# Kernel optimization log

Measured on AMD Instinct MI355X. Metric: run time of the kernel, lower is better.

Reference implementation:

```python
import math
import jax
import jax.numpy as jnp
from jax import lax

D_MODEL = 1024
BATCH = 2
SEQ = 16384
DEPTH = 2

GRID_W = 64
CTX_LEN = 256
EPS = 1e-6
N_MOD = 6

POOL_GROUPS = 4
POOL_GDIM = D_MODEL // 16
POOL_DIM = POOL_GROUPS * POOL_GDIM
POOL_WINDOWS = (2, 4, 8, 16)

SSD_HEADS = 4
SSD_HEAD_DIM = 64
SSD_INNER = SSD_HEADS * SSD_HEAD_DIM
SSD_GROUPS = 2
SSD_STATE = 64
SSD_CONV = 5
SSD_CHUNK = 128
SSD_DIRS = 2
SSD_XBC = SSD_INNER + 2 * SSD_GROUPS * SSD_STATE
SSD_PROJ = SSD_INNER + SSD_XBC + SSD_DIRS * SSD_HEADS

ATTN_HEADS = 4
ATTN_KV_HEADS = 2
HEAD_DIM = 128
ATTN_REP = ATTN_HEADS // ATTN_KV_HEADS
ATTN_DIM = ATTN_HEADS * HEAD_DIM
KV_DIM = ATTN_KV_HEADS * HEAD_DIM
ATTN_PROJ = ATTN_DIM + 2 * KV_DIM
Q_BLOCK = 128
ROPE_THETA = 10000.0

D_MIX = POOL_DIM + SSD_INNER + ATTN_DIM
D_IN = POOL_DIM + SSD_PROJ + ATTN_PROJ
D_FF = -(-(8 * D_MODEL) // (3 * 256)) * 256


def rmsnorm(x, w):
    xf = x.astype(jnp.float32)
    xf = xf * lax.rsqrt(jnp.mean(xf * xf, axis=-1, keepdims=True) + EPS)
    return xf.astype(x.dtype) * w


def modulation(cond, w_mod, b_mod):
    m = jax.nn.silu(cond) @ w_mod + b_mod
    return [t[:, None, :] for t in jnp.split(m, N_MOD, axis=-1)]


def adaln(h, w, shift, scale):
    return rmsnorm(h, w) * (1 + scale) + shift


def centred_mean_minus_self(u, w):
    L = u.shape[1]
    cs = jnp.cumsum(u.astype(jnp.float32), axis=1)
    cs = jnp.concatenate([jnp.zeros_like(cs[:, :1]), cs], axis=1)
    t = jnp.arange(L)
    lo = jnp.clip(t - w // 2, 0, L)
    hi = jnp.clip(t - w // 2 + w, 0, L)
    cnt = (hi - lo).astype(jnp.float32)[None, :, None]
    mean = (jnp.take(cs, hi, axis=1) - jnp.take(cs, lo, axis=1)) / cnt
    return mean.astype(u.dtype) - u


def pool_mixer(u, pool_w, pool_scale):
    Bsz, L, _ = u.shape
    ug = u.reshape(Bsz, L, POOL_GROUPS, POOL_GDIM)
    pooled = jnp.stack([centred_mean_minus_self(ug[:, :, g], w) for g, w in enumerate(POOL_WINDOWS)], axis=2)
    out = jnp.einsum('blgc,gcd->blgd', pooled, pool_w).reshape(Bsz, L, POOL_DIM)
    return out * pool_scale


def dwconv_centred(u, w, b):
    pad = w.shape[0] // 2
    out = lax.conv_general_dilated(u, w[:, None, :].astype(u.dtype), window_strides=(1,),
                                   padding=[(pad, pad)], dimension_numbers=('NWC', 'WIO', 'NWC'),
                                   feature_group_count=u.shape[-1])
    return out + b


def ssd_prep(u, conv_w, conv_b):
    Bsz, L, _ = u.shape
    z = u[..., :SSD_INNER]
    xbc = jax.nn.silu(dwconv_centred(u[..., SSD_INNER:SSD_INNER + SSD_XBC], conv_w, conv_b))
    xh = xbc[..., :SSD_INNER].reshape(Bsz, L, SSD_HEADS, SSD_HEAD_DIM)
    bc = xbc[..., SSD_INNER:].reshape(Bsz, L, 2, SSD_GROUPS, SSD_STATE)
    rep = SSD_HEADS // SSD_GROUPS
    Bm = jnp.repeat(bc[:, :, 0], rep, axis=2)
    Cm = jnp.repeat(bc[:, :, 1], rep, axis=2)
    dt_raw = u[..., SSD_INNER + SSD_XBC:].reshape(Bsz, L, SSD_DIRS, SSD_HEADS)
    return z, xh, Bm, Cm, dt_raw


def segsum(a):
    T = a.shape[-1]
    cs = jnp.cumsum(a, axis=-1)
    diff = cs[..., :, None] - cs[..., None, :]
    mask = jnp.tril(jnp.ones((T, T), dtype=bool))
    return jnp.where(mask, diff, -jnp.inf)


def ssd_scan(xh, dt, A, Bm, Cm, h0, with_output):
    Bsz, L, H, P = xh.shape
    N = Bm.shape[-1]
    nc = L // SSD_CHUNK
    x = (xh * dt[..., None]).reshape(Bsz, nc, SSD_CHUNK, H, P)
    a = (dt * A).reshape(Bsz, nc, SSD_CHUNK, H).transpose(0, 3, 1, 2)
    Bc = Bm.reshape(Bsz, nc, SSD_CHUNK, H, N)
    Cc = Cm.reshape(Bsz, nc, SSD_CHUNK, H, N)
    a_cs = jnp.cumsum(a, axis=-1)
    decay_states = jnp.exp(a_cs[..., -1:] - a_cs)
    states = jnp.einsum('bclhn,bhcl,bclhp->bchpn', Bc, decay_states, x)
    states = jnp.concatenate([h0[:, None].astype(states.dtype), states], axis=1)
    chunk_decay = jnp.exp(segsum(jnp.pad(a_cs[..., -1], ((0, 0), (0, 0), (1, 0)))))
    new_states = jnp.einsum('bhzc,bchpn->bzhpn', chunk_decay, states)
    prev_states, final = new_states[:, :-1], new_states[:, -1]
    if not with_output:
        return None, final
    Lmat = jnp.exp(segsum(a))
    scores = jnp.einsum('bclhn,bcshn->bhcls', Cc, Bc) * Lmat
    y_diag = jnp.einsum('bhcls,bcshp->bclhp', scores, x)
    y_off = jnp.einsum('bclhn,bchpn,bhcl->bclhp', Cc, prev_states, jnp.exp(a_cs))
    return (y_diag + y_off).reshape(Bsz, L, H, P), final


def gated_rmsnorm(y, z, w):
    Bsz, L = y.shape[:2]
    g = (y.reshape(Bsz, L, SSD_INNER) * jax.nn.silu(z.astype(jnp.float32))).reshape(Bsz, L, SSD_GROUPS, -1)
    g = g * lax.rsqrt(jnp.mean(g * g, axis=-1, keepdims=True) + EPS)
    return g.reshape(Bsz, L, SSD_INNER).astype(z.dtype) * w


def ssd_bidirectional(pc, px, dt_bias, a_log, d_skip, ssd_norm_w, need_ctx):
    zc, xc, Bc, Cc, dtc = pc
    zx, xx, Bx, Cx, dtx = px
    Bsz = xx.shape[0]
    y_x = jnp.zeros(xx.shape, jnp.float32)
    y_c = jnp.zeros(xc.shape, jnp.float32)
    for d in range(SSD_DIRS):
        flip = (lambda t: jnp.flip(t, axis=1)) if d == 1 else (lambda t: t)
        A = -jnp.exp(a_log[d].astype(jnp.float32))
        dt_c = jax.nn.softplus(dtc[:, :, d].astype(jnp.float32) + dt_bias[d])
        dt_x = jax.nn.softplus(dtx[:, :, d].astype(jnp.float32) + dt_bias[d])
        h0 = jnp.zeros((Bsz, SSD_HEADS, SSD_HEAD_DIM, SSD_STATE), jnp.float32)
        yc_d, hc = ssd_scan(flip(xc), flip(dt_c), A, flip(Bc), flip(Cc), h0, need_ctx)
        yx_d, _ = ssd_scan(flip(xx), flip(dt_x), A, flip(Bx), flip(Cx), hc, True)
        y_x = y_x + flip(yx_d) + d_skip[d][:, None] * xx
        if need_ctx:
            y_c = y_c + flip(yc_d) + d_skip[d][:, None] * xc
    out_x = gated_rmsnorm(y_x, zx, ssd_norm_w)
    out_c = gated_rmsnorm(y_c, zc, ssd_norm_w) if need_ctx else None
    return out_c, out_x


def axial_rope_tables(L):
    rows = L // GRID_W
    row_ids = jnp.repeat(jnp.arange(rows, dtype=jnp.float32), GRID_W)
    col_ids = jnp.tile(jnp.arange(GRID_W, dtype=jnp.float32), rows)
    axis_dim = HEAD_DIM // 2
    inv_freq = ROPE_THETA ** (-jnp.arange(0, axis_dim, 2, dtype=jnp.float32) / axis_dim)
    ang_r = row_ids[:, None] * inv_freq[None, :]
    ang_c = col_ids[:, None] * inv_freq[None, :]
    return jnp.cos(ang_r), jnp.sin(ang_r), jnp.cos(ang_c), jnp.sin(ang_c)


def rope_half(x, cos, sin):
    m = x.shape[-1] // 2
    x1, x2 = x[..., :m], x[..., m:]
    cos = cos[:, None, :].astype(x.dtype)
    sin = sin[:, None, :].astype(x.dtype)
    return jnp.concatenate([x1 * cos - x2 * sin, x1 * sin + x2 * cos], axis=-1)


def apply_axial_rope(x, tables):
    cr, sr, cc, sc = tables
    h = HEAD_DIM // 2
    return jnp.concatenate([rope_half(x[..., :h], cr, sr), rope_half(x[..., h:], cc, sc)], axis=-1)


def attn_split(u, q_norm_w, k_norm_w):
    Bsz, L, _ = u.shape
    q = rmsnorm(u[..., :ATTN_DIM].reshape(Bsz, L, ATTN_HEADS, HEAD_DIM), q_norm_w)
    k = rmsnorm(u[..., ATTN_DIM:ATTN_DIM + KV_DIM].reshape(Bsz, L, ATTN_KV_HEADS, HEAD_DIM), k_norm_w)
    v = u[..., ATTN_DIM + KV_DIM:].reshape(Bsz, L, ATTN_KV_HEADS, HEAD_DIM)
    return q, k, v


def gqa_attend(qblk, k, v):
    s = jnp.einsum('bqgrd,bkgd->bgrqk', qblk, k).astype(jnp.float32) * (HEAD_DIM ** -0.5)
    p = jax.nn.softmax(s, axis=-1).astype(v.dtype)
    return jnp.einsum('bgrqk,bkgd->bqgrd', p, v)


def latent_attention(q, k_all, v_all):
    Bsz, L = q.shape[:2]
    nb = L // Q_BLOCK
    qb = q.reshape(Bsz, nb, Q_BLOCK, ATTN_KV_HEADS, ATTN_REP, HEAD_DIM).transpose(1, 0, 2, 3, 4, 5)
    out = lax.map(lambda qblk: gqa_attend(qblk, k_all, v_all), qb)
    return out.transpose(1, 0, 2, 3, 4, 5).reshape(Bsz, L, ATTN_DIM)


def context_attention(q, k, v):
    Bsz, L = q.shape[:2]
    qg = q.reshape(Bsz, L, ATTN_KV_HEADS, ATTN_REP, HEAD_DIM)
    return gqa_attend(qg, k, v).reshape(Bsz, L, ATTN_DIM)


def swiglu(h, w1, w3, w2):
    return (jax.nn.silu(h @ w1) * (h @ w3)) @ w2


def hybrid_layer(xs, cs, c, c_ctx, norm1_w, norm2_w, w_mod, b_mod, w_in, pool_w, pool_scale,
                 conv_w, conv_b, dt_bias, a_log, d_skip, ssd_norm_w, q_norm_w, k_norm_w,
                 w_out, w1, w3, w2, rope, need_ctx):
    sh1x, sc1x, g1x, sh2x, sc2x, g2x = modulation(c, w_mod, b_mod)
    sh1c, sc1c, g1c, sh2c, sc2c, g2c = modulation(c_ctx[None, :], w_mod, b_mod)
    ux = adaln(xs, norm1_w, sh1x, sc1x) @ w_in
    uc = adaln(cs, norm1_w, sh1c, sc1c) @ w_in
    o_ssd, o_att = POOL_DIM, POOL_DIM + SSD_PROJ

    pool_x = pool_mixer(ux[..., :o_ssd], pool_w, pool_scale)
    ssd_c, ssd_x = ssd_bidirectional(ssd_prep(uc[..., o_ssd:o_att], conv_w, conv_b),
                                     ssd_prep(ux[..., o_ssd:o_att], conv_w, conv_b),
                                     dt_bias, a_log, d_skip, ssd_norm_w, need_ctx)
    qx, kx, vx = attn_split(ux[..., o_att:], q_norm_w, k_norm_w)
    qc, kc, vc = attn_split(uc[..., o_att:], q_norm_w, k_norm_w)
    qx = apply_axial_rope(qx, rope)
    kx = apply_axial_rope(kx, rope)
    attn_x = latent_attention(qx, jnp.concatenate([kc, kx], axis=1), jnp.concatenate([vc, vx], axis=1))

    mix_x = jnp.concatenate([pool_x, ssd_x.astype(xs.dtype), attn_x], axis=-1) @ w_out
    xs = xs + g1x * mix_x
    xs = xs + g2x * swiglu(adaln(xs, norm2_w, sh2x, sc2x), w1, w3, w2)

    if need_ctx:
        pool_c = pool_mixer(uc[..., :o_ssd], pool_w, pool_scale)
        attn_c = context_attention(qc, kc, vc)
        mix_c = jnp.concatenate([pool_c, ssd_c.astype(cs.dtype), attn_c], axis=-1) @ w_out
        cs = cs + g1c * mix_c
        cs = cs + g2c * swiglu(adaln(cs, norm2_w, sh2c, sc2c), w1, w3, w2)
    return xs, cs


def setup_inputs(seed: int = 0) -> dict:
    key = jax.random.key(seed)
    ks = jax.random.split(key, 24)
    f32 = jnp.float32

    def nrm(k, shape, scale):
# ... rest of the reference not shown
```

## Files before the change

### kernel.hip

```cpp
#include <hip/hip_runtime.h>
#include <hip/hip_bf16.h>
#include <hip/hip_cooperative_groups.h>
#include <cstdio>
#include <cstdint>
namespace cg = cooperative_groups;


namespace pg8 {
#define PG8_LAS __attribute__((address_space(3)))
typedef unsigned short bf16_t;
typedef short bf16x8 __attribute__((ext_vector_type(8)));
typedef float f32x4 __attribute__((ext_vector_type(4)));
typedef unsigned u32x4 __attribute__((ext_vector_type(4)));
constexpr int BM = 256, BK = 64, HALF = 128, HTB = HALF * BK * 2  , STAGE_BYTES = 8 * HTB, NXCD = 8, WGM = 8;

__host__ __device__ __forceinline__ int lds_byte(int r, int c) { const int st = (r >> 4) * 2 + (c >> 5), rr = r & 15, cc = c & 31, ob = rr * 64 + cc * 2; return st * 1024 + (ob ^ (((ob >> 9) & 1) << 5)); }
__host__ __device__ __forceinline__ void stage_rc(int b, int& R, int& C) { const int st = b / 1024, sb = b % 1024, swz = sb ^ (((sb >> 9) & 1) << 5); R = (st >> 1) * 16 + swz / 64; C = (st & 1) * 32 + (swz % 64) / 2; }
__host__ __device__ __forceinline__ int perm32(int rho) { const int n = rho >> 4, i = rho & 15; return 8 * (i >> 2) + 4 * n + (i & 3); }

struct Unit { int pm, pn; };
struct Gemm { const bf16_t* A; const bf16_t* Bt; int M, N, K; };

struct StaticOrder {
    int nM, nN, nwg, G, c;
// ... 540 lines not shown
__device__ __forceinline__ void phase_modreduce(const Params& P, int tid, int G, const int bid) {
    const float* MP = (const float*)(P.ws + WS_MODP); float* MOD = (float*)(P.ws + WS_MOD);
    for (int i = bid * 512 + tid; i < 2 * 3 * NMODV; i += G * 512) { const int l = i / (3 * NMODV), r = i % (3 * NMODV), wh = r / NMODV, col = r % NMODV;
        float v = P.b_mod[l * NMODV + col];
#pragma unroll
        for (int ks = 0; ks < 8; ++ks) v += MP[(size_t)((l * 8 + ks) * 3 + wh) * NMODV + col];
        MOD[i] = v; }
}

template <class T>
__device__ __forceinline__ void phase_norm(const T* xl, const T* xc, const float* nw, const float* mod  , int sh_off, int sc_off,
                                           bf16u* HN, int skip_ctx, int lane, int wave, int G, const int bid) {
    const int gw = bid * 8 + wave, NGW = G * 8; int cur = -1; f32x4 a[4], s[4];
    for (int m = gw; m < MROWS; m += NGW) {
        const int b = m / SEQU, j = m % SEQU; const bool isc = j < CTXL; if (isc && skip_ctx) continue;
        const int wh = isc ? 2 : b; const T* src = isc ? xc + (size_t)(b * CTXL + j) * DM : xl + (size_t)(b * LSEQ + j - CTXL) * DM;
        if (wh != cur) { cur = wh;
#pragma unroll
            for (int jj = 0; jj < 4; ++jj) { const int k = 8 * lane + 4 * (jj & 1) + 512 * (jj >> 1); const f32x4 w = *(const f32x4*)(nw + k), sc = *(const f32x4*)(mod + wh * NMODV + sc_off + k);
                a[jj] = w * (sc + 1.0f); s[jj] = *(const f32x4*)(mod + wh * NMODV + sh_off + k); } }
        f32x4 v[4]; float ss = 0.f;
#pragma unroll
        for (int h = 0; h < 2; ++h) pg8::ld8(src + 8 * lane + 512 * h, v[2 * h], v[2 * h + 1]);
#pragma unroll
        for (int jj = 0; jj < 4; ++jj) ss += (v[jj].x * v[jj].x + v[jj].y * v[jj].y) + (v[jj].z * v[jj].z + v[jj].w * v[jj].w);
        const float rstd = rsqrtf(wave_sum(ss, lane) * (1.0f / DM) + EPSN);
#pragma unroll
        for (int h = 0; h < 2; ++h) pg8::st8(HN + (size_t)m * DM + 8 * lane + 512 * h, (v[2 * h] * rstd) * a[2 * h] + s[2 * h], (v[2 * h + 1] * rstd) * a[2 * h + 1] + s[2 * h + 1]);
    }
}

__device__ __forceinline__ float ssd_dt_arrays(const Params& P, int l, int row0, float* ARR_dt, float* ARR_acs, int lane, int wave) {
    const float* DT = (const float*)(P.ws + WS_DT);
    const float bias = P.dt_bias[l * 8 + wave], A = -__expf(P.a_log[l * 8 + wave]);
    const float d0 = softplusf(DT[(size_t)(row0 + lane) * 8 + wave] + bias), d1 = softplusf(DT[(size_t)(row0 + 64 + lane) * 8 + wave] + bias);
    float p0 = d0 * A, p1 = d1 * A, tot;
    if (wave < 4) {
#pragma unroll
        for (int o = 1; o < 64; o <<= 1) { const float t0 = bperm(p0, lane - o), t1 = bperm(p1, lane - o); if (lane >= o) { p0 += t0; p1 += t1; } }
        const float tot0 = rdlane(p0, 63); p1 += tot0; tot = rdlane(p1, 63);
    } else {
#pragma unroll
        for (int o = 1; o < 64; o <<= 1) { const float t0 = bperm(p0, lane + o), t1 = bperm(p1, lane + o); if (lane + o < 64) { p0 += t0; p1 += t1; } }
        const float tot1 = rdlane(p1, 0); p0 += tot1; tot = rdlane(p0, 0);
    }
    ARR_dt[wave * 128 + lane] = d0; ARR_dt[wave * 128 + 64 + lane] = d1; ARR_acs[wave * 128 + lane] = p0; ARR_acs[wave * 128 + 64 + lane] = p1;
    return tot;
}
constexpr int XT_LD = 136;
__device__ __forceinline__ int xt_row(int ch) { return ch * XT_LD + (ch >> 3) * 8; }
constexpr int XT_BYTES = (256 * XT_LD + 32 * 8) * 2, BT_BYTES = (128 * XT_LD + 16 * 8) * 2;

#ifndef MIX_CHUNK_REP
#define MIX_CHUNK_REP 1
#endif
#ifndef MIX_POOL_REP
#define MIX_POOL_REP 1
#endif
__device__ __forceinline__ void phase_mixprep(const Params& P, int l, unsigned char* lds, int tid, int lane, int wave, int G, const int bid, const bool do_qk) {
    bf16u* U = (bf16u*)(P.ws + WS_U); bf16u* XBC = (bf16u*)(P.ws + WS_XBC); bf16u* MIX = (bf16u*)(P.ws + WS_MIX);
    const int fr = lane & 15, fq = lane >> 4;
    {
        bf16u* XT = (bf16u*)lds; bf16u* BT = (bf16u*)(lds + XT_BYTES); float* ARR_dt = (float*)(lds + XT_BYTES + BT_BYTES); float* ARR_acs = (float*)(lds + XT_BYTES + BT_BYTES + 4096);
        const int cbk = tid & 63, tq = tid >> 6;
        float cw[5][8], cbv[8];
#pragma unroll
        for (int j = 0; j < 5; ++j)
#pragma unroll
            for (int c = 0; c < 8; ++c) cw[j][c] = P.conv_w[(size_t)(l * 5 + j) * 512 + 8 * cbk + c];
#pragma unroll
        for (int c = 0; c < 8; ++c) cbv[c] = P.conv_b[l * 512 + 8 * cbk + c];
        for (int _cr = 0; _cr < MIX_CHUNK_REP; ++_cr)
        for (int ci = bid; ci < NCHUNK; ci += G) {
            const int b = ci / CPB, cb = ci % CPB, row0 = ci * 128;
            const int seq_lo = b * SEQU + (cb < 2 ? 0 : CTXL), seq_hi = b * SEQU + (cb < 2 ? CTXL : SEQU);
            const float tot = ssd_dt_arrays(P, l, row0, ARR_dt, ARR_acs, lane, wave);
            if (lane == 0) ((float*)(P.ws + WS_CD))[ci * 8 + wave] = __expf(tot);
            float win[5][8], olo[8]; unsigned tp[8][4];
#pragma unroll
            for (int j = 0; j < 4; ++j) { const int rr = row0 + 16 * tq + j - 2; u32x4 raw = {0u, 0u, 0u, 0u};
                if (rr >= seq_lo && rr < seq_hi) raw = *(const u32x4*)(U + (size_t)rr * NU + 512 + 8 * cbk);
                win[j][0] = bflo(raw.x); win[j][1] = bfhi(raw.x); win[j][2] = bflo(raw.y); win[j][3] = bfhi(raw.y); win[j][4] = bflo(raw.z); win[j][5] = bfhi(raw.z); win[j][6] = bflo(raw.w); win[j][7] = bfhi(raw.w); }
#pragma unroll
            for (int p = 0; p < 16; ++p) {
                const int tau = 16 * tq + p, rr = row0 + tau + 2; u32x4 raw = {0u, 0u, 0u, 0u};
                if (rr >= seq_lo && rr < seq_hi) raw = *(const u32x4*)(U + (size_t)rr * NU + 512 + 8 * cbk);
                { const int sl = (p + 4) % 5; win[sl][0] = bflo(raw.x); win[sl][1] = bfhi(raw.x); win[sl][2] = bflo(raw.y); win[sl][3] = bfhi(raw.y); win[sl][4] = bflo(raw.z); win[sl][5] = bfhi(raw.z); win[sl][6] = bflo(raw.w); win[sl][7] = bfhi(raw.w); }
                float o[8];
#pragma unroll
                for (int c = 0; c < 8; ++c) { float acc = cbv[c];
#pragma unroll
                    for (int j = 0; j < 5; ++j) acc += cw[j][c] * win[(p + j) % 5][c];
                    o[c] = siluf(acc); }
                u32x4 w; w.x = pk2(o[0], o[1]); w.y = pk2(o[2], o[3]); w.z = pk2(o[4], o[5]); w.w = pk2(o[6], o[7]);
                *(u32x4*)(XBC + (size_t)(row0 + tau) * 512 + 8 * cbk) = w;
                if ((p & 1) == 0) {
#pragma unroll
                    for (int c = 0; c < 8; ++c) olo[c] = o[c];
                } else {
#pragma unroll
                    for (int c = 0; c < 8; ++c) tp[c][(p & 7) >> 1] = pk2(olo[c], o[c]);
                }
                if ((p & 7) == 7 && cbk < 48) {
                    bf16u* T = (cbk < 32 ? XT + xt_row(8 * cbk) : BT + xt_row(8 * (cbk - 32))) + 16 * tq + (p - 7);
#pragma unroll
                    for (int c = 0; c < 8; ++c) { u32x4 tw = {tp[c][0], tp[c][1], tp[c][2], tp[c][3]}; *(u32x4*)(T + c * XT_LD) = tw; }
                }
            }
            __syncthreads();
            {
                const int h = wave & 3, g = h >> 1;
                f32x4 acc[4][4];
#pragma unroll
                for (int m = 0; m < 4; ++m)
#pragma unroll
                    for (int n = 0; n < 4; ++n) acc[m][n] = (f32x4){0.f, 0.f, 0.f, 0.f};
#pragma unroll
                for (int ks = 0; ks < 4; ++ks) {
                    const int tb = 32 * ks + 8 * fq; float wg[8];
#pragma unroll
                    for (int j = 0; j < 8; ++j) wg[j] = __expf(tot - ARR_acs[wave * 128 + tb + j]) * ARR_dt[wave * 128 + tb + j];
                    bf16x8 Af[4], Bf[4];
#pragma unroll
                    for (int m = 0; m < 4; ++m) { const u32x4 raw = *(const u32x4*)(XT + xt_row(h * 64 + 16 * m + fr) + tb);
                        u32x4 sc; sc.x = pk2(bflo(raw.x) * wg[0], bfhi(raw.x) * wg[1]); sc.y = pk2(bflo(raw.y) * wg[2], bfhi(raw.y) * wg[3]);
                        sc.z = pk2(bflo(raw.z) * wg[4], bfhi(raw.z) * wg[5]); sc.w = pk2(bflo(raw.w) * wg[6], bfhi(raw.w) * wg[7]);
                        Af[m] = __builtin_bit_cast(bf16x8, sc); }
#pragma unroll
                    for (int n = 0; n < 4; ++n) Bf[n] = *(const bf16x8*)(BT + xt_row(g * 64 + 16 * n + fr) + tb);
#pragma unroll
                    for (int m = 0; m < 4; ++m)
#pragma unroll
                        for (int n = 0; n < 4; ++n) acc[m][n] = __builtin_amdgcn_mfma_f32_16x16x32_bf16(Bf[n], Af[m], acc[m][n], 0, 0, 0);
                }
                float* ST = (float*)(P.ws + WS_ST) + (size_t)(ci * 8 + wave) * 4096;
#pragma unroll
                for (int m = 0; m < 4; ++m)
#pragma unroll
                    for (int n = 0; n < 4; ++n) *(f32x4*)(ST + (16 * m + fr) * 64 + 16 * n + 4 * fq) = acc[m][n];
            }
            __syncthreads();
        }
    }
    {
        bf16u* UT = (bf16u*)lds; bf16u* PL = (bf16u*)(lds + 40960); constexpr int PL_LD = 264;
        const int g = wave & 3, th = wave >> 2;
        bf16x8 Wf[4][2];
#pragma unroll
        for (int nt = 0; nt < 4; ++nt)
#pragma unroll
            for (int ks = 0; ks < 2; ++ks) { const float* wp = P.pool_w + (size_t)((l * 4 + g) * 64 + 32 * ks + 8 * fq) * 64 + 16 * nt + fr;
                u32x4 w; w.x = pk2(wp[0], wp[64]); w.y = pk2(wp[128], wp[192]); w.z = pk2(wp[256], wp[320]); w.w = pk2(wp[384], wp[448]); Wf[nt][ks] = __builtin_bit_cast(bf16x8, w); }
        f32x4 pscv[4];
#pragma unroll
// ... 160 lines not shown
            for (int d = 0; d < 2; ++d) { const bf16u* sp = SP + (size_t)(ci * 8 + d * 4 + h) * 4096 + fr * 64 + 8 * fq;
#pragma unroll
                for (int pt = 0; pt < 4; ++pt)
#pragma unroll
                    for (int ks = 0; ks < 2; ++ks) Sf[d][pt][ks] = *(const bf16x8*)(sp + (16 * pt) * 64 + 32 * ks); }
            const float dsk = P.d_skip[l * 8 + h] + P.d_skip[l * 8 + 4 + h];
            u32x2 xrv[4], zrv[4];
            { const bf16u* xrp = XBC + (size_t)r * 512 + h * 64 + 4 * fq; const bf16u* zrp = U + (size_t)r * NU + 256 + h * 64 + 4 * fq;
#pragma unroll
              for (int pt = 0; pt < 4; ++pt) { xrv[pt] = *(const u32x2*)(xrp + 16 * pt); zrv[pt] = *(const u32x2*)(zrp + 16 * pt); } }
            const bf16u* cp = BC + (size_t)tau * BC_LD + 128 + 64 * g + 8 * fq;
#pragma unroll
            for (int ks = 0; ks < 2; ++ks) Cf[ks] = *(const bf16x8*)(cp + 32 * ks);
            f32x4 Gm[8];
            const bf16u* bp = BC + (size_t)fr * BC_LD + 64 * g + 8 * fq;
#pragma unroll
            for (int nt = 0; nt < 8; ++nt) { Gm[nt] = (f32x4){0.f, 0.f, 0.f, 0.f};
#pragma unroll
                for (int ks = 0; ks < 2; ++ks) { const bf16x8 Bf = *(const bf16x8*)(bp + nt * 16 * BC_LD + 32 * ks);
                    Gm[nt] = __builtin_amdgcn_mfma_f32_16x16x32_bf16(Bf, Cf[ks], Gm[nt], 0, 0, 0); } }
            const float* acf = ARR_acs + h * 128; const float* acb = ARR_acs + (4 + h) * 128; const float* dtfp = ARR_dt + h * 128; const float* dtbp = ARR_dt + (4 + h) * 128;
            const float af_t = acf[tau], ab_t = acb[tau];
            int frl = fr; asm volatile("" : "+v"(frl));
            const bf16u* xtp = XT + xt_row(h * 64 + fr) + 4 * fq;
#pragma unroll
            for (int ks = 0; ks < 4; ++ks) {
                float mv[8];
#pragma unroll
                for (int hf = 0; hf < 2; ++hf) { const int nt = 2 * ks + hf, rho0 = 16 * nt + 4 * fq;
                    if (nt != wave) {
                        const bool lower = nt < wave; const float a_t = lower ? af_t : ab_t;
                        const f32x4 a_r = *(const f32x4*)((lower ? acf : acb) + rho0), dt_r = *(const f32x4*)((lower ? dtfp : dtbp) + rho0);
#pragma unroll
                        for (int i = 0; i < 4; ++i) mv[hf * 4 + i] = Gm[nt][i] * (__expf(a_t - a_r[i]) * dt_r[i]);
                    } else {
                        const f32x4 af_r = *(const f32x4*)(acf + rho0), ab_r = *(const f32x4*)(acb + rho0);
                        const f32x4 dtf = *(const f32x4*)(dtfp + rho0), dtb = *(const f32x4*)(dtbp + rho0);
#pragma unroll
                        for (int i = 0; i < 4; ++i) { const bool lw = (4 * fq + i) < frl;
                            const float arg = lw ? af_t - af_r[i] : ab_t - ab_r[i]; float f = __expf(arg) * (lw ? dtf[i] : dtb[i]);
                            if ((4 * fq + i) == frl) f = dtf[i] + dtb[i];
                            mv[hf * 4 + i] = Gm[nt][i] * f; }
                    } }
                u32x4 mw; mw.x = pk2(mv[0], mv[1]); mw.y = pk2(mv[2], mv[3]); mw.z = pk2(mv[4], mv[5]); mw.w = pk2(mv[6], mv[7]);
                const bf16x8 Mf = __builtin_bit_cast(bf16x8, mw);
#pragma unroll
                for (int pt = 0; pt < 4; ++pt) { const bf16u* xp = xtp + (16 * pt) * XT_LD + 2 * pt * 8 + 32 * ks;
                    const u32x2 x0 = *(const u32x2*)xp, x1 = *(const u32x2*)(xp + 16); const u32x4 xw = {x0.x, x0.y, x1.x, x1.y};
                    Y[pt] = __builtin_amdgcn_mfma_f32_16x16x32_bf16(__builtin_bit_cast(bf16x8, xw), Mf, Y[pt], 0, 0, 0); }
            }
#pragma unroll
            for (int d = 0; d < 2; ++d) {
                const float e = __expf(d == 0 ? af_t : ab_t);
#pragma unroll
                for (int pt = 0; pt < 4; ++pt) { f32x4 Z = {0.f, 0.f, 0.f, 0.f};
#pragma unroll
                    for (int ks = 0; ks < 2; ++ks) Z = __builtin_amdgcn_mfma_f32_16x16x32_bf16(Sf[d][pt][ks], Cf[ks], Z, 0, 0, 0);
                    Y[pt] += Z * e; }
            }
            float ssq = 0.f;
#pragma unroll
            for (int pt = 0; pt < 4; ++pt) {
                const u32x2 xr = xrv[pt], zr = zrv[pt];
                f32x4 y = Y[pt]; y.x += dsk * bflo(xr.x); y.y += dsk * bfhi(xr.x); y.z += dsk * bflo(xr.y); y.w += dsk * bfhi(xr.y);
                y.x *= siluf(bflo(zr.x)); y.y *= siluf(bfhi(zr.x)); y.z *= siluf(bflo(zr.y)); y.w *= siluf(bfhi(zr.y));
                Y[pt] = y; ssq += (y.x * y.x + y.y * y.y) + (y.z * y.z + y.w * y.w); }
            if ((h & 1) == 0) {
#pragma unroll
                for (int pt = 0; pt < 4; ++pt) Yp[pt] = Y[pt];
                ssq_p = ssq;
            } else {
                ssq += ssq_p; ssq += bperm(ssq, lane ^ 16); ssq += bperm(ssq, lane ^ 32); ssq = rsqrtf(ssq * (1.0f / 128.0f) + EPSN);
                const float* nwp = P.ssd_norm_w + l * 256 + (h - 1) * 64 + 4 * fq; bf16u* op = MIX + (size_t)r * DM + 256 + (h - 1) * 64 + 4 * fq;
#pragma unroll
                for (int pt = 0; pt < 4; ++pt) { const f32x4 o0 = Yp[pt] * ssq * *(const f32x4*)(nwp + 16 * pt), o1 = Y[pt] * ssq * *(const f32x4*)(nwp + 64 + 16 * pt);
                    u32x2 w0, w1; w0.x = pk2(o0.x, o0.y); w0.y = pk2(o0.z, o0.w); w1.x = pk2(o1.x, o1.y); w1.y = pk2(o1.z, o1.w);
                    *(u32x2*)(op + 16 * pt) = w0; *(u32x2*)(op + 64 + 16 * pt) = w1; }
            }
        }
        __syncthreads();
    }
}


template <int K, class RT, class OT>
__device__ __forceinline__ void ctx_gemm_resid(const bf16u* A  , const bf16u* Wt  , const RT* res_ctx, OT* out_ctx, const float* gate_ctx,
                                               unsigned char* lds, int tid, int lane, int wave, int G, int bid) {
    constexpr int KW = K / 8, PLD = 68; static_assert(KW % 32 == 0, "K/8 must be a multiple of the MFMA k-step");
    const int fr = lane & 15, fq = lane >> 4; float* PS = (float*)lds;
    for (int it = bid; it < 128; it += G) {
        const int mt = it >> 4, nt64 = it & 15;
        const bf16u* ap[4]; const bf16u* bp[4];
#pragma unroll
        for (int q = 0; q < 4; ++q) { const int c = mt * 64 + q * 16 + fr;
            ap[q] = A + ((size_t)(c >> 8) * SEQU + (c & 255)) * K + wave * KW + 8 * fq;
            bp[q] = Wt + (size_t)(nt64 * 64 + q * 16 + fr) * K + wave * KW + 8 * fq; }
        f32x4 acc[4][4];
#pragma unroll
        for (int mi = 0; mi < 4; ++mi)
#pragma unroll
            for (int ni = 0; ni < 4; ++ni) acc[mi][ni] = (f32x4){0.f, 0.f, 0.f, 0.f};
#pragma unroll 4
        for (int k = 0; k < KW; k += 32) { bf16x8 af[4], bfr[4];
#pragma unroll
            for (int q = 0; q < 4; ++q) { af[q] = *(const bf16x8*)(ap[q] + k); bfr[q] = *(const bf16x8*)(bp[q] + k); }
#pragma unroll
            for (int mi = 0; mi < 4; ++mi)
#pragma unroll
                for (int ni = 0; ni < 4; ++ni) acc[mi][ni] = __builtin_amdgcn_mfma_f32_16x16x32_bf16(bfr[ni], af[mi], acc[mi][ni], 0, 0, 0); }
#pragma unroll
        for (int mi = 0; mi < 4; ++mi)
#pragma unroll
            for (int ni = 0; ni < 4; ++ni) *(f32x4*)(PS + (size_t)(wave * 64 + 16 * mi + fr) * PLD + 16 * ni + 4 * fq) = acc[mi][ni];
        __syncthreads();
        { const int row = tid >> 3, c8 = (tid & 7) * 8; f32x4 s0 = {0.f, 0.f, 0.f, 0.f}, s1 = s0;
#pragma unroll
          for (int w = 0; w < 8; ++w) { s0 += *(const f32x4*)(PS + (size_t)(w * 64 + row) * PLD + c8); s1 += *(const f32x4*)(PS + (size_t)(w * 64 + row) * PLD + c8 + 4); }
          const int col = nt64 * 64 + c8; const size_t o = (size_t)(mt * 64 + row) * DM + col; f32x4 r0, r1; pg8::ld8(res_ctx + o, r0, r1);
          pg8::st8(out_ctx + o, r0 + *(const f32x4*)(gate_ctx + col) * s0, r1 + *(const f32x4*)(gate_ctx + col + 4) * s1); }
        __syncthreads();
    }
}

__device__ __forceinline__ void ctx_up_swiglu(const bf16u* HN  , const bf16u* W13  , bf16u* ACT,
                                              unsigned char* lds, int tid, int lane, int wave, int G, int bid) {
    constexpr int KW = DM / 8, PLD = 68;
    const int fr = lane & 15, fq = lane >> 4; float* PS = (float*)lds;
    for (int it = bid; it < 8 * 22 * 4; it += G) {
        const int mt = it / 88, r = it % 88, pn = r >> 2, sb = r & 3;
        const bf16u* ap[4]; const bf16u* bp[4];
#pragma unroll
        for (int q = 0; q < 4; ++q) { const int c = mt * 64 + q * 16 + fr;
            ap[q] = HN + ((size_t)(c >> 8) * SEQU + (c & 255)) * DM + wave * KW + 8 * fq;
            bp[q] = W13 + (size_t)(256 * pn + (q >> 1) * 128 + 32 * sb + 16 * (q & 1) + fr) * DM + wave * KW + 8 * fq; }
        f32x4 acc[4][4];
#pragma unroll
        for (int mi = 0; mi < 4; ++mi)
#pragma unroll
            for (int ni = 0; ni < 4; ++ni) acc[mi][ni] = (f32x4){0.f, 0.f, 0.f, 0.f};
#pragma unroll
        for (int k = 0; k < KW; k += 32) { bf16x8 af[4], bfr[4];
#pragma unroll
            for (int q = 0; q < 4; ++q) { af[q] = *(const bf16x8*)(ap[q] + k); bfr[q] = *(const bf16x8*)(bp[q] + k); }
#pragma unroll
            for (int mi = 0; mi < 4; ++mi)
#pragma unroll
                for (int ni = 0; ni < 4; ++ni) acc[mi][ni] = __builtin_amdgcn_mfma_f32_16x16x32_bf16(bfr[ni], af[mi], acc[mi][ni], 0, 0, 0); }
#pragma unroll
        for (int mi = 0; mi < 4; ++mi)
#pragma unroll
            for (int ni = 0; ni < 4; ++ni) *(f32x4*)(PS + (size_t)(wave * 64 + 16 * mi + fr) * PLD + 16 * ni + 4 * fq) = acc[mi][ni];
        __syncthreads();
        if (tid < 256) { const int row = tid >> 2, f8 = (tid & 3) * 8; f32x4 g0 = {0.f, 0.f, 0.f, 0.f}, g1 = g0, u0 = g0, u1 = g0;
#pragma unroll
            for (int w = 0; w < 8; ++w) { const float* p = PS + (size_t)(w * 64 + row) * PLD + f8;
                g0 += *(const f32x4*)p; g1 += *(const f32x4*)(p + 4); u0 += *(const f32x4*)(p + 32); u1 += *(const f32x4*)(p + 36); }
            const int c = mt * 64 + row; u32x4 wv;
            wv.x = pk2(pg8::EpiSwiGLU::sw(g0.x, u0.x), pg8::EpiSwiGLU::sw(g0.y, u0.y)); wv.y = pk2(pg8::EpiSwiGLU::sw(g0.z, u0.z), pg8::EpiSwiGLU::sw(g0.w, u0.w));
            wv.z = pk2(pg8::EpiSwiGLU::sw(g1.x, u1.x), pg8::EpiSwiGLU::sw(g1.y, u1.y)); wv.w = pk2(pg8::EpiSwiGLU::sw(g1.z, u1.z), pg8::EpiSwiGLU::sw(g1.w, u1.w));
            *(u32x4*)(ACT + ((size_t)(c >> 8) * SEQU + (c & 255)) * DFF + 128 * pn + 32 * sb + f8) = wv; }
        __syncthreads();
    }
}

#define LAS __attribute__((address_space(3)))
#define XB_TMO      128
#define XB_XCNT(j)  (256  + 64 * (j))
#define XB_XSUB(j)  (1280 + 64 * (j))
#define XB_XGEN(j)  (2304 + 64 * (j))
#define XB_TOP      3328
#define XB_TOPGEN   3392
#define XCD_BAR_WORDS 3456
#define XB_SPIN_CAP (1u << 18)

__device__ __forceinline__ unsigned xb_ld(unsigned* p)              { return __hip_atomic_load(p, __ATOMIC_RELAXED, __HIP_MEMORY_SCOPE_AGENT); }
__device__ __forceinline__ unsigned xb_add(unsigned* p, unsigned v) { return __hip_atomic_fetch_add(p, v, __ATOMIC_RELAXED, __HIP_MEMORY_SCOPE_AGENT); }
__device__ __forceinline__ unsigned xb_xcc_id() { return (unsigned)__builtin_amdgcn_s_getreg((3 << 11) | 20) & 0xFu; }
#define XB_SPIN(cond, bar) do { unsigned _sp = 0; while (cond) { __builtin_amdgcn_s_sleep(1); \
    if ((++_sp & 255u) == 0u) { if (xb_ld(&(bar)[XB_TMO])) break; if (_sp > XB_SPIN_CAP) { atomicAdd(&(bar)[XB_TMO], 1u); break; } } } } while (0)

struct XcdBarrier {
    unsigned* bar; unsigned x;
    volatile LAS unsigned* st;
};

__device__ __forceinline__ XcdBarrier xcd_barrier_post(unsigned* bar, volatile LAS unsigned* st, const int tid_) {
    XcdBarrier b; b.bar = bar; b.x = xb_xcc_id(); b.st = st;
    if (tid_ == 0) (void)xb_add(&bar[XB_XCNT(b.x)], 1u);
    return b;
}
__device__ __forceinline__ void xcd_barrier_complete(unsigned* bar, unsigned x, unsigned& nloc, unsigned& nx) {
    const unsigned G = gridDim.x * gridDim.y * gridDim.z;
    unsigned sum, cnt, mine, sp = 0u;
// ... 72 lines not shown
#define TMASK 0xFFFF
#endif
#define EN(t) (((TMASK) >> (t)) & 1)
#ifndef DUPMASK
#define DUPMASK 0
#endif
#ifndef DUPMASK0
#define DUPMASK0 DUPMASK
#endif
#ifndef DUPMASK1
#define DUPMASK1 DUPMASK
#endif
#define NREP(t) (((((l_ == 0 ? (DUPMASK0) : (DUPMASK1))) >> (t)) & 1) ? 2 : 1)
#define IN(k) (lo <= (k) && (k) < hi)
#ifndef SCAN_DUP
#define SCAN_DUP 1
#endif
#ifndef BAR_DUP
#define BAR_DUP 1
#endif
#define SEAM(k) do { if (IN(k) && IN((k) + 1)) { if ((k) == 0) { grid.sync(); FRESH_TID(tb_); bar = xcd_barrier_post(bar.bar, bar.st, tb_); } else { FRESH_TID(tb_); for (int _b = 0; _b < BAR_DUP; ++_b) xcd_barrier(bar, tb_); } } } while (0)
#define FRESH() FRESH_TID(tid) int bid = blockIdx.x; asm volatile("" : "+s"(bid)); int G = gridDim.x; asm volatile("" : "+s"(G)); const int lane = tid & 63, wave = __builtin_amdgcn_readfirstlane(tid >> 6); (void)lane; (void)wave; \
    const Params P = load_params(TAB, lo, hi); unsigned char* const ws = P.ws; (void)ws;
    constexpr int l_ = 0;
    if (EN(0) && IN(0)) { for (int rep = 0; rep < NREP(0); ++rep) { FRESH(); phase_prep(P, lds, tid, lane, wave, G, bid); } } SEAM(0);
    if (EN(1) && IN(1)) { for (int rep = 0; rep < NREP(1); ++rep) { FRESH(); phase_modreduce(P, tid, G, bid); } } SEAM(1);
    { constexpr int l = 0; constexpr int l_ = 0;
        const int pb = 2 + 9 * l; const int skip = l;
#define LAYER_PTRS() const float* mod = (const float*)(ws + WS_MOD) + (size_t)l * 3 * NMODV; (void)mod; \
        bf16u* XSL = (bf16u*)(ws + WS_XSL); bf16u* XSC = (bf16u*)(ws + WS_XSC); (void)XSL; (void)XSC; bf16u* HN = (bf16u*)(ws + WS_HN); (void)HN;
        if (EN(2) && IN(pb + 0)) { for (int rep = 0; rep < NREP(2); ++rep) { FRESH(); LAYER_PTRS(); phase_norm<float>(P.x, P.ctx, P.norm1_w + l * DM, mod, 0, 1024, HN, 0, lane, wave, G, bid); } } SEAM(pb + 0);
        if (EN(3) && IN(pb + 1)) { for (int rep = 0; rep < NREP(3); ++rep) { FRESH(); LAYER_PTRS(); pg8::Gemm g{HN, (const bf16u*)(ws + WS_WIN) + (size_t)l * NIN * 1024, MROWS, NIN, DM}; pg8::OrderX S; S.init(MROWS / 256, NIN, G, bid, 0);
            pg8::EpiInProj E{(bf16u*)(ws + WS_U), (float*)(ws + WS_DT)};
            pg8::gemm_phase<pg8::EpiInProj, pg8::OrderX, true, true>(ldsl, g, S, E, tid);
            { const int nwg = 130 * 9, R = (nwg + G - 1) / G, fi = nwg - (R - 1) * G;
              if (nwg % G == 0) prep_layer1_weights(P, lds, lane, wave, bid, G); else if (bid >= fi) prep_layer1_weights(P, lds, lane, wave, bid - fi, G - fi); } } } SEAM(pb + 1);
        if (EN(4) && IN(pb + 2)) { for (int rep = 0; rep < NREP(4); ++rep) { FRESH(); phase_mixprep(P, l, lds, tid, lane, wave, G, bid, rep == NREP(4) - 1); } } SEAM(pb + 2);
        if (EN(5) && IN(pb + 3)) { for (int rep = 0; rep < NREP(5); ++rep) { { FRESH(); for (int _s = 0; _s < SCAN_DUP; ++_s) phase_scan(P, tid, G, bid); } __syncthreads(); { FRESH(); phase_attn(P, l, lds, G, tid, bid); } } } SEAM(pb + 3);
        if (EN(6) && IN(pb + 4)) { for (int rep = 0; rep < NREP(6); ++rep) { FRESH(); phase_ssdout(P, l, lds, tid, lane, wave, G, bid); } } SEAM(pb + 4);
        if (EN(7) && IN(pb + 5)) { for (int rep = 0; rep < NREP(7); ++rep) { FRESH(); LAYER_PTRS(); if (l == 0) { ctx_gemm_resid<DM, float, bf16u>((const bf16u*)(ws + WS_MIX), (const bf16u*)(ws + WS_WOUT), P.ctx, XSC, mod + 2048 + 2 * NMODV, lds, tid, lane, wave, G, bid); __syncthreads(); }
            pg8::Gemm g{(const bf16u*)(ws + WS_MIX), (const bf16u*)(ws + WS_WOUT) + (size_t)l * 1024 * 1024, MROWS, DM, DM}; pg8::OrderX S; S.init(128, DM, G, bid, 1);
            pg8::EpiResid<float, bf16u> E{P.x, P.ctx, XSL, XSC, mod + 2048};
            pg8::gemm_phase<pg8::EpiResid<float, bf16u>, pg8::OrderX, true, true>(ldsl, g, S, E, tid); } } SEAM(pb + 5);
        if (EN(8) && IN(pb + 6)) { for (int rep = 0; rep < NREP(8); ++rep) { FRESH(); LAYER_PTRS(); phase_norm<bf16u>(XSL, XSC, P.norm2_w + l * DM, mod, 3072, 4096, HN, skip, lane, wave, G, bid); } } SEAM(pb + 6);
        if (EN(9) && IN(pb + 7)) { for (int rep = 0; rep < NREP(9); ++rep) { FRESH(); LAYER_PTRS(); ctx_up_swiglu(HN, (const bf16u*)(ws + WS_W13), (bf16u*)(ws + WS_ACT), lds, tid, lane, wave, G, bid); __syncthreads();
            pg8::Gemm g{HN, (const bf16u*)(ws + WS_W13) + (size_t)l * 2 * DFF * 1024, MROWS, 2 * DFF, DM}; pg8::OrderX S; S.init(128, 2 * DFF, G, bid, 1);
            pg8::EpiSwiGLU E{(bf16u*)(ws + WS_ACT)};
            pg8::gemm_phase<pg8::EpiSwiGLU, pg8::OrderX, true, true>(ldsl, g, S, E, tid); } } SEAM(pb + 7);
        if (EN(10) && IN(pb + 8)) { for (int rep = 0; rep < NREP(10); ++rep) { FRESH(); LAYER_PTRS(); if (l == 0) { ctx_gemm_resid<DFF, bf16u, bf16u>((const bf16u*)(ws + WS_ACT), (const bf16u*)(ws + WS_W2), XSC, XSC, mod + 5120 + 2 * NMODV, lds, tid, lane, wave, G, bid); __syncthreads(); }
            pg8::Gemm g{(const bf16u*)(ws + WS_ACT), (const bf16u*)(ws + WS_W2) + (size_t)l * 1024 * DFF, MROWS, DM, DFF}; pg8::OrderX S; S.init(128, DM, G, bid, 1);
            pg8::EpiResid<bf16u, bf16u> E{XSL, XSC, XSL, XSC, mod + 5120};
            pg8::gemm_phase<pg8::EpiResid<bf16u, bf16u>, pg8::OrderX, true, true>(ldsl, g, S, E, tid); } } SEAM(pb + 8);
        }
    { constexpr int l = 1; constexpr int l_ = 1;
        const int pb = 2 + 9 * l; const int skip = l;
#undef LAYER_PTRS
#define LAYER_PTRS() const float* mod = (const float*)(ws + WS_MOD) + (size_t)l * 3 * NMODV; (void)mod; \
        bf16u* XSL = (bf16u*)(ws + WS_XSL); bf16u* XSC = (bf16u*)(ws + WS_XSC); (void)XSL; (void)XSC; bf16u* HN = (bf16u*)(ws + WS_HN); (void)HN;
        if (EN(2) && IN(pb + 0)) { for (int rep = 0; rep < NREP(2); ++rep) { FRESH(); LAYER_PTRS(); phase_norm<bf16u>(XSL, XSC, P.norm1_w + l * DM, mod, 0, 1024, HN, 0, lane, wave, G, bid); } } SEAM(pb + 0);
        if (EN(3) && IN(pb + 1)) { for (int rep = 0; rep < NREP(3); ++rep) { FRESH(); LAYER_PTRS(); pg8::Gemm g{HN, (const bf16u*)(ws + WS_WIN) + (size_t)l * NIN * 1024, MROWS, NIN, DM}; pg8::OrderX S; S.init(MROWS / 256, NIN, G, bid, 0);
            pg8::EpiInProj E{(bf16u*)(ws + WS_U), (float*)(ws + WS_DT)};
            pg8::gemm_phase<pg8::EpiInProj, pg8::OrderX, true, true>(ldsl, g, S, E, tid); } } SEAM(pb + 1);
        if (EN(4) && IN(pb + 2)) { for (int rep = 0; rep < NREP(4); ++rep) { FRESH(); phase_mixprep(P, l, lds, tid, lane, wave, G, bid, rep == NREP(4) - 1); } } SEAM(pb + 2);
        if (EN(5) && IN(pb + 3)) { for (int rep = 0; rep < NREP(5); ++rep) { { FRESH(); for (int _s = 0; _s < SCAN_DUP; ++_s) phase_scan(P, tid, G, bid); } __syncthreads(); { FRESH(); phase_attn(P, l, lds, G, tid, bid); } } } SEAM(pb + 3);
        if (EN(6) && IN(pb + 4)) { for (int rep = 0; rep < NREP(6); ++rep) { FRESH(); phase_ssdout(P, l, lds, tid, lane, wave, G, bid); } } SEAM(pb + 4);
        if (EN(7) && IN(pb + 5)) { for (int rep = 0; rep < NREP(7); ++rep) { FRESH(); LAYER_PTRS(); if (l == 0) { ctx_gemm_resid<DM, bf16u, bf16u>((const bf16u*)(ws + WS_MIX), (const bf16u*)(ws + WS_WOUT), XSC, XSC, mod + 2048 + 2 * NMODV, lds, tid, lane, wave, G, bid); __syncthreads(); }
            pg8::Gemm g{(const bf16u*)(ws + WS_MIX), (const bf16u*)(ws + WS_WOUT) + (size_t)l * 1024 * 1024, MROWS, DM, DM}; pg8::OrderX S; S.init(128, DM, G, bid, 1);
            pg8::EpiResid<bf16u, bf16u> E{XSL, XSC, XSL, XSC, mod + 2048};
            pg8::gemm_phase<pg8::EpiResid<bf16u, bf16u>, pg8::OrderX, true, true>(ldsl, g, S, E, tid); } } SEAM(pb + 5);
        if (EN(8) && IN(pb + 6)) { for (int rep = 0; rep < NREP(8); ++rep) { FRESH(); LAYER_PTRS(); phase_norm<bf16u>(XSL, XSC, P.norm2_w + l * DM, mod, 3072, 4096, HN, skip, lane, wave, G, bid); } } SEAM(pb + 6);
        if (EN(9) && IN(pb + 7)) { for (int rep = 0; rep < NREP(9); ++rep) { FRESH(); LAYER_PTRS(); pg8::Gemm g{HN, (const bf16u*)(ws + WS_W13) + (size_t)l * 2 * DFF * 1024, MROWS, 2 * DFF, DM}; pg8::OrderX S; S.init(skip ? 128 : 130, 2 * DFF, G, bid, skip);
            pg8::EpiSwiGLU E{(bf16u*)(ws + WS_ACT)};
            pg8::gemm_phase<pg8::EpiSwiGLU, pg8::OrderX, true, true>(ldsl, g, S, E, tid); } } SEAM(pb + 7);
        if (EN(10) && IN(pb + 8)) { for (int rep = 0; rep < NREP(10); ++rep) { FRESH(); LAYER_PTRS(); if (l == 0) { ctx_gemm_resid<DFF, bf16u, bf16u>((const bf16u*)(ws + WS_ACT), (const bf16u*)(ws + WS_W2), XSC, XSC, mod + 5120 + 2 * NMODV, lds, tid, lane, wave, G, bid); __syncthreads(); }
            pg8::Gemm g{(const bf16u*)(ws + WS_ACT), (const bf16u*)(ws + WS_W2) + (size_t)l * 1024 * DFF, MROWS, DM, DFF}; pg8::OrderX S; S.init(128, DM, G, bid, 1);
            pg8::EpiResid<bf16u, float> E{XSL, XSC, P.out, P.out, mod + 5120};
            pg8::gemm_phase<pg8::EpiResid<bf16u, float>, pg8::OrderX, true, true>(ldsl, g, S, E, tid); } } SEAM(pb + 8);
        }
#undef IN
#undef SEAM
}

#ifndef MK_PER_PHASE
#define MK_PER_PHASE 0
#endif
extern "C" void kernel_launch(void* const* d_in, const int* in_sizes, int n_in, void* d_out, int out_size, void* d_ws, size_t ws_size, hipStream_t stream) {
    static int grid = 0;
    if (grid == 0) {
        if (n_in != 23 || in_sizes[0] != NBATCH * LSEQ * DM || out_size != NBATCH * LSEQ * DM || ws_size < WS_END) {
            fprintf(stderr, "kernel_launch: unexpected shapes (n_in %d, in0 %d, out %d, ws %zu)\n", n_in, n_in > 0 ? in_sizes[0] : -1, out_size, ws_size); grid = -1; return; }
        int dev = 0, cus = 0, per_cu = 0;
        (void)hipGetDevice(&dev); (void)hipDeviceGetAttribute(&cus, hipDeviceAttributeMultiprocessorCount, dev);
        if (hipFuncSetAttribute((const void*)hybrid_fwd, hipFuncAttributeMaxDynamicSharedMemorySize, LDS_BYTES) != hipSuccess) { fprintf(stderr, "kernel_launch: hipFuncSetAttribute failed\n"); grid = -1; return; }
        if (hipOccupancyMaxActiveBlocksPerMultiprocessor(&per_cu, (const void*)hybrid_fwd, 512, LDS_BYTES) != hipSuccess || per_cu < 1) { fprintf(stderr, "kernel_launch: occupancy query gives %d\n", per_cu); per_cu = 1; }
        (void)hipGetLastError();
        grid = cus * (per_cu > 1 ? 1 : per_cu);
        if (grid <= 0) grid = 256;
    }
    if (grid < 0) return;
    Params p{};
    const float** pp = (const float**)&p;
    for (int i = 0; i < 23; ++i) pp[i] = (const float*)d_in[i];
    p.out = (float*)d_out; p.ws = (unsigned char*)d_ws;
#if MK_PER_PHASE
    for (int ph = 0; ph < NPHASE; ++ph) { p.ph_lo = ph; p.ph_hi = ph + 1; hipLaunchKernelGGL(hybrid_fwd, dim3(grid), dim3(512), LDS_BYTES, stream, p); }
#else
// ... 7 lines not shown
```

Baseline: 4.244 ms.

## Use exp2 for SSD decays and fold context rows into FFN up-projection GEMM

The SSD decay constant A is pre-scaled by log2(e), so every decay exponential becomes a native exp2 instruction instead of __expf. The separate context up-projection/SwiGLU routine is removed; the main FFN up GEMM now covers the context rows too (130 row tiles instead of 128) in the variants that previously used it. The layer-1 weight preparation moves from the tail of the input-projection GEMM to the tail of the FFN up GEMM, using idle workgroups in that phase's last wave. The aim is to cut transcendental cost and replace a split-K context GEMM with more uniform tile work, at the cost of a changed load balance in the FFN phase.

```diff
diff --git a/kernel.hip b/kernel.hip
--- a/kernel.hip
+++ b/kernel.hip
@@ -596,7 +596,7 @@
 
 __device__ __forceinline__ float ssd_dt_arrays(const Params& P, int l, int row0, float* ARR_dt, float* ARR_acs, int lane, int wave) {
     const float* DT = (const float*)(P.ws + WS_DT);
-    const float bias = P.dt_bias[l * 8 + wave], A = -__expf(P.a_log[l * 8 + wave]);
+    const float bias = P.dt_bias[l * 8 + wave], A = -__expf(P.a_log[l * 8 + wave]) * 1.4426950408889634f;
     const float d0 = softplusf(DT[(size_t)(row0 + lane) * 8 + wave] + bias), d1 = softplusf(DT[(size_t)(row0 + 64 + lane) * 8 + wave] + bias);
     float p0 = d0 * A, p1 = d1 * A, tot;
     if (wave < 4) {
@@ -639,7 +639,7 @@
             const int b = ci / CPB, cb = ci % CPB, row0 = ci * 128;
             const int seq_lo = b * SEQU + (cb < 2 ? 0 : CTXL), seq_hi = b * SEQU + (cb < 2 ? CTXL : SEQU);
             const float tot = ssd_dt_arrays(P, l, row0, ARR_dt, ARR_acs, lane, wave);
-            if (lane == 0) ((float*)(P.ws + WS_CD))[ci * 8 + wave] = __expf(tot);
+            if (lane == 0) ((float*)(P.ws + WS_CD))[ci * 8 + wave] = __builtin_amdgcn_exp2f(tot);
             float win[5][8], olo[8]; unsigned tp[8][4];
 #pragma unroll
             for (int j = 0; j < 4; ++j) { const int rr = row0 + 16 * tq + j - 2; u32x4 raw = {0u, 0u, 0u, 0u};
@@ -683,7 +683,7 @@
                 for (int ks = 0; ks < 4; ++ks) {
                     const int tb = 32 * ks + 8 * fq; float wg[8];
 #pragma unroll
-                    for (int j = 0; j < 8; ++j) wg[j] = __expf(tot - ARR_acs[wave * 128 + tb + j]) * ARR_dt[wave * 128 + tb + j];
+                    for (int j = 0; j < 8; ++j) wg[j] = __builtin_amdgcn_exp2f(tot - ARR_acs[wave * 128 + tb + j]) * ARR_dt[wave * 128 + tb + j];
                     bf16x8 Af[4], Bf[4];
 #pragma unroll
                     for (int m = 0; m < 4; ++m) { const u32x4 raw = *(const u32x4*)(XT + xt_row(h * 64 + 16 * m + fr) + tb);
@@ -910,13 +910,13 @@
                         const bool lower = nt < wave; const float a_t = lower ? af_t : ab_t;
                         const f32x4 a_r = *(const f32x4*)((lower ? acf : acb) + rho0), dt_r = *(const f32x4*)((lower ? dtfp : dtbp) + rho0);
 #pragma unroll
-                        for (int i = 0; i < 4; ++i) mv[hf * 4 + i] = Gm[nt][i] * (__expf(a_t - a_r[i]) * dt_r[i]);
+                        for (int i = 0; i < 4; ++i) mv[hf * 4 + i] = Gm[nt][i] * (__builtin_amdgcn_exp2f(a_t - a_r[i]) * dt_r[i]);
                     } else {
                         const f32x4 af_r = *(const f32x4*)(acf + rho0), ab_r = *(const f32x4*)(acb + rho0);
                         const f32x4 dtf = *(const f32x4*)(dtfp + rho0), dtb = *(const f32x4*)(dtbp + rho0);
 #pragma unroll
                         for (int i = 0; i < 4; ++i) { const bool lw = (4 * fq + i) < frl;
-                            const float arg = lw ? af_t - af_r[i] : ab_t - ab_r[i]; float f = __expf(arg) * (lw ? dtf[i] : dtb[i]);
+                            const float arg = lw ? af_t - af_r[i] : ab_t - ab_r[i]; float f = __builtin_amdgcn_exp2f(arg) * (lw ? dtf[i] : dtb[i]);
                             if ((4 * fq + i) == frl) f = dtf[i] + dtb[i];
                             mv[hf * 4 + i] = Gm[nt][i] * f; }
                     } }
@@ -929,7 +929,7 @@
             }
 #pragma unroll
             for (int d = 0; d < 2; ++d) {
-                const float e = __expf(d == 0 ? af_t : ab_t);
+                const float e = __builtin_amdgcn_exp2f(d == 0 ? af_t : ab_t);
 #pragma unroll
                 for (int pt = 0; pt < 4; ++pt) { f32x4 Z = {0.f, 0.f, 0.f, 0.f};
 #pragma unroll
@@ -996,47 +996,6 @@
           for (int w = 0; w < 8; ++w) { s0 += *(const f32x4*)(PS + (size_t)(w * 64 + row) * PLD + c8); s1 += *(const f32x4*)(PS + (size_t)(w * 64 + row) * PLD + c8 + 4); }
           const int col = nt64 * 64 + c8; const size_t o = (size_t)(mt * 64 + row) * DM + col; f32x4 r0, r1; pg8::ld8(res_ctx + o, r0, r1);
           pg8::st8(out_ctx + o, r0 + *(const f32x4*)(gate_ctx + col) * s0, r1 + *(const f32x4*)(gate_ctx + col + 4) * s1); }
-        __syncthreads();
-    }
-}
-
-__device__ __forceinline__ void ctx_up_swiglu(const bf16u* HN  , const bf16u* W13  , bf16u* ACT,
-                                              unsigned char* lds, int tid, int lane, int wave, int G, int bid) {
-    constexpr int KW = DM / 8, PLD = 68;
-    const int fr = lane & 15, fq = lane >> 4; float* PS = (float*)lds;
-    for (int it = bid; it < 8 * 22 * 4; it += G) {
-        const int mt = it / 88, r = it % 88, pn = r >> 2, sb = r & 3;
-        const bf16u* ap[4]; const bf16u* bp[4];
-#pragma unroll
-        for (int q = 0; q < 4; ++q) { const int c = mt * 64 + q * 16 + fr;
-            ap[q] = HN + ((size_t)(c >> 8) * SEQU + (c & 255)) * DM + wave * KW + 8 * fq;
-            bp[q] = W13 + (size_t)(256 * pn + (q >> 1) * 128 + 32 * sb + 16 * (q & 1) + fr) * DM + wave * KW + 8 * fq; }
-        f32x4 acc[4][4];
-#pragma unroll
-        for (int mi = 0; mi < 4; ++mi)
-#pragma unroll
-            for (int ni = 0; ni < 4; ++ni) acc[mi][ni] = (f32x4){0.f, 0.f, 0.f, 0.f};
-#pragma unroll
-        for (int k = 0; k < KW; k += 32) { bf16x8 af[4], bfr[4];
-#pragma unroll
-            for (int q = 0; q < 4; ++q) { af[q] = *(const bf16x8*)(ap[q] + k); bfr[q] = *(const bf16x8*)(bp[q] + k); }
-#pragma unroll
-            for (int mi = 0; mi < 4; ++mi)
-#pragma unroll
-                for (int ni = 0; ni < 4; ++ni) acc[mi][ni] = __builtin_amdgcn_mfma_f32_16x16x32_bf16(bfr[ni], af[mi], acc[mi][ni], 0, 0, 0); }
-#pragma unroll
-        for (int mi = 0; mi < 4; ++mi)
-#pragma unroll
-            for (int ni = 0; ni < 4; ++ni) *(f32x4*)(PS + (size_t)(wave * 64 + 16 * mi + fr) * PLD + 16 * ni + 4 * fq) = acc[mi][ni];
-        __syncthreads();
-        if (tid < 256) { const int row = tid >> 2, f8 = (tid & 3) * 8; f32x4 g0 = {0.f, 0.f, 0.f, 0.f}, g1 = g0, u0 = g0, u1 = g0;
-#pragma unroll
-            for (int w = 0; w < 8; ++w) { const float* p = PS + (size_t)(w * 64 + row) * PLD + f8;
-                g0 += *(const f32x4*)p; g1 += *(const f32x4*)(p + 4); u0 += *(const f32x4*)(p + 32); u1 += *(const f32x4*)(p + 36); }
-            const int c = mt * 64 + row; u32x4 wv;
-            wv.x = pk2(pg8::EpiSwiGLU::sw(g0.x, u0.x), pg8::EpiSwiGLU::sw(g0.y, u0.y)); wv.y = pk2(pg8::EpiSwiGLU::sw(g0.z, u0.z), pg8::EpiSwiGLU::sw(g0.w, u0.w));
-            wv.z = pk2(pg8::EpiSwiGLU::sw(g1.x, u1.x), pg8::EpiSwiGLU::sw(g1.y, u1.y)); wv.w = pk2(pg8::EpiSwiGLU::sw(g1.z, u1.z), pg8::EpiSwiGLU::sw(g1.w, u1.w));
-            *(u32x4*)(ACT + ((size_t)(c >> 8) * SEQU + (c & 255)) * DFF + 128 * pn + 32 * sb + f8) = wv; }
         __syncthreads();
     }
 }
@@ -1175,9 +1134,7 @@
         if (EN(2) && IN(pb + 0)) { for (int rep = 0; rep < NREP(2); ++rep) { FRESH(); LAYER_PTRS(); phase_norm<float>(P.x, P.ctx, P.norm1_w + l * DM, mod, 0, 1024, HN, 0, lane, wave, G, bid); } } SEAM(pb + 0);
         if (EN(3) && IN(pb + 1)) { for (int rep = 0; rep < NREP(3); ++rep) { FRESH(); LAYER_PTRS(); pg8::Gemm g{HN, (const bf16u*)(ws + WS_WIN) + (size_t)l * NIN * 1024, MROWS, NIN, DM}; pg8::OrderX S; S.init(MROWS / 256, NIN, G, bid, 0);
             pg8::EpiInProj E{(bf16u*)(ws + WS_U), (float*)(ws + WS_DT)};
-            pg8::gemm_phase<pg8::EpiInProj, pg8::OrderX, true, true>(ldsl, g, S, E, tid);
-            { const int nwg = 130 * 9, R = (nwg + G - 1) / G, fi = nwg - (R - 1) * G;
-              if (nwg % G == 0) prep_layer1_weights(P, lds, lane, wave, bid, G); else if (bid >= fi) prep_layer1_weights(P, lds, lane, wave, bid - fi, G - fi); } } } SEAM(pb + 1);
+            pg8::gemm_phase<pg8::EpiInProj, pg8::OrderX, true, true>(ldsl, g, S, E, tid); } } SEAM(pb + 1);
         if (EN(4) && IN(pb + 2)) { for (int rep = 0; rep < NREP(4); ++rep) { FRESH(); phase_mixprep(P, l, lds, tid, lane, wave, G, bid, rep == NREP(4) - 1); } } SEAM(pb + 2);
         if (EN(5) && IN(pb + 3)) { for (int rep = 0; rep < NREP(5); ++rep) { { FRESH(); for (int _s = 0; _s < SCAN_DUP; ++_s) phase_scan(P, tid, G, bid); } __syncthreads(); { FRESH(); phase_attn(P, l, lds, G, tid, bid); } } } SEAM(pb + 3);
         if (EN(6) && IN(pb + 4)) { for (int rep = 0; rep < NREP(6); ++rep) { FRESH(); phase_ssdout(P, l, lds, tid, lane, wave, G, bid); } } SEAM(pb + 4);
@@ -1186,10 +1143,11 @@
             pg8::EpiResid<float, bf16u> E{P.x, P.ctx, XSL, XSC, mod + 2048};
             pg8::gemm_phase<pg8::EpiResid<float, bf16u>, pg8::OrderX, true, true>(ldsl, g, S, E, tid); } } SEAM(pb + 5);
         if (EN(8) && IN(pb + 6)) { for (int rep = 0; rep < NREP(8); ++rep) { FRESH(); LAYER_PTRS(); phase_norm<bf16u>(XSL, XSC, P.norm2_w + l * DM, mod, 3072, 4096, HN, skip, lane, wave, G, bid); } } SEAM(pb + 6);
-        if (EN(9) && IN(pb + 7)) { for (int rep = 0; rep < NREP(9); ++rep) { FRESH(); LAYER_PTRS(); ctx_up_swiglu(HN, (const bf16u*)(ws + WS_W13), (bf16u*)(ws + WS_ACT), lds, tid, lane, wave, G, bid); __syncthreads();
-            pg8::Gemm g{HN, (const bf16u*)(ws + WS_W13) + (size_t)l * 2 * DFF * 1024, MROWS, 2 * DFF, DM}; pg8::OrderX S; S.init(128, 2 * DFF, G, bid, 1);
+        if (EN(9) && IN(pb + 7)) { for (int rep = 0; rep < NREP(9); ++rep) { FRESH(); LAYER_PTRS(); pg8::Gemm g{HN, (const bf16u*)(ws + WS_W13) + (size_t)l * 2 * DFF * 1024, MROWS, 2 * DFF, DM}; pg8::OrderX S; S.init(skip ? 128 : 130, 2 * DFF, G, bid, skip);
             pg8::EpiSwiGLU E{(bf16u*)(ws + WS_ACT)};
-            pg8::gemm_phase<pg8::EpiSwiGLU, pg8::OrderX, true, true>(ldsl, g, S, E, tid); } } SEAM(pb + 7);
+            pg8::gemm_phase<pg8::EpiSwiGLU, pg8::OrderX, true, true>(ldsl, g, S, E, tid);
+            if (l == 0) { const int nwg = 130 * 22, R = (nwg + G - 1) / G, fi = nwg - (R - 1) * G;
+                if (nwg % G == 0) prep_layer1_weights(P, lds, lane, wave, bid, G); else if (bid >= fi) prep_layer1_weights(P, lds, lane, wave, bid - fi, G - fi); } } } SEAM(pb + 7);
         if (EN(10) && IN(pb + 8)) { for (int rep = 0; rep < NREP(10); ++rep) { FRESH(); LAYER_PTRS(); if (l == 0) { ctx_gemm_resid<DFF, bf16u, bf16u>((const bf16u*)(ws + WS_ACT), (const bf16u*)(ws + WS_W2), XSC, XSC, mod + 5120 + 2 * NMODV, lds, tid, lane, wave, G, bid); __syncthreads(); }
             pg8::Gemm g{(const bf16u*)(ws + WS_ACT), (const bf16u*)(ws + WS_W2) + (size_t)l * 1024 * DFF, MROWS, DM, DFF}; pg8::OrderX S; S.init(128, DM, G, bid, 1);
             pg8::EpiResid<bf16u, bf16u> E{XSL, XSC, XSL, XSC, mod + 5120};
@@ -1214,7 +1172,9 @@
         if (EN(8) && IN(pb + 6)) { for (int rep = 0; rep < NREP(8); ++rep) { FRESH(); LAYER_PTRS(); phase_norm<bf16u>(XSL, XSC, P.norm2_w + l * DM, mod, 3072, 4096, HN, skip, lane, wave, G, bid); } } SEAM(pb + 6);
         if (EN(9) && IN(pb + 7)) { for (int rep = 0; rep < NREP(9); ++rep) { FRESH(); LAYER_PTRS(); pg8::Gemm g{HN, (const bf16u*)(ws + WS_W13) + (size_t)l * 2 * DFF * 1024, MROWS, 2 * DFF, DM}; pg8::OrderX S; S.init(skip ? 128 : 130, 2 * DFF, G, bid, skip);
             pg8::EpiSwiGLU E{(bf16u*)(ws + WS_ACT)};
-            pg8::gemm_phase<pg8::EpiSwiGLU, pg8::OrderX, true, true>(ldsl, g, S, E, tid); } } SEAM(pb + 7);
+            pg8::gemm_phase<pg8::EpiSwiGLU, pg8::OrderX, true, true>(ldsl, g, S, E, tid);
+            if (l == 0) { const int nwg = 130 * 22, R = (nwg + G - 1) / G, fi = nwg - (R - 1) * G;
+                if (nwg % G == 0) prep_layer1_weights(P, lds, lane, wave, bid, G); else if (bid >= fi) prep_layer1_weights(P, lds, lane, wave, bid - fi, G - fi); } } } SEAM(pb + 7);
         if (EN(10) && IN(pb + 8)) { for (int rep = 0; rep < NREP(10); ++rep) { FRESH(); LAYER_PTRS(); if (l == 0) { ctx_gemm_resid<DFF, bf16u, bf16u>((const bf16u*)(ws + WS_ACT), (const bf16u*)(ws + WS_W2), XSC, XSC, mod + 5120 + 2 * NMODV, lds, tid, lane, wave, G, bid); __syncthreads(); }
             pg8::Gemm g{(const bf16u*)(ws + WS_ACT), (const bf16u*)(ws + WS_W2) + (size_t)l * 1024 * DFF, MROWS, DM, DFF}; pg8::OrderX S; S.init(128, DM, G, bid, 1);
             pg8::EpiResid<bf16u, float> E{XSL, XSC, P.out, P.out, mod + 5120};
```

Result: no change. 4.209 ms (median of 2 runs) (-0.8%).
